# Performance work log

Measured on AMD Instinct MI355X. Metric: run time of the kernel, lower is better.

The kernel has to match this reference:

```python
"""Hybrid bidirectional encoder trunk (DEPTH layers) applied to two request groups with shared weights.

Per layer:
  h = RMSNorm(x)
  one combined input projection h @ w_in -> [NA q,k,v | retention q,k,v,g | branch gate logits A,R]
  branch A: 2-D neighbourhood attention on the 64-wide token grid (8x16 clamped window, learned 2-D relative bias)
  branch R: bidirectional multi-scale retention (chunkwise recurrent, one scan per direction, per-head GroupNorm, swish gate)
  each branch projected to D_MODEL, merged by per-channel sigmoid gates from h, then one output projection; residual add
  h = RMSNorm(x); gated MLP with centred depthwise conv (width 3) between up-projection and activation; residual add
Final RMSNorm.

Inputs : x_prompt (BATCH, SEQ, D_MODEL), x_sample (DEC_BATCH, DEC_SEQ, D_MODEL), weights stacked over DEPTH.
Outputs: (y_prompt (BATCH, SEQ, D_MODEL), y_sample (DEC_BATCH, DEC_SEQ, D_MODEL)).
"""
import jax, jax.numpy as jnp
from jax import lax
import numpy as np

D_MODEL = 1024
BATCH = 16
SEQ = 4096
DEPTH = 4
DEC_BATCH = 1
DEC_SEQ = 16384

GRID_W = 64
NA_HEADS = 8
NA_HEAD_DIM = 64
NA_WIDTH = NA_HEADS * NA_HEAD_DIM
NA_WH = 8
NA_WW = 16
RET_HEADS = 4
RET_QK_DIM = 128
RET_V_DIM = 256
RET_QK_WIDTH = RET_HEADS * RET_QK_DIM
RET_V_WIDTH = RET_HEADS * RET_V_DIM
RET_CHUNK = 128
ROPE_BASE = 10000.0
D_FF = 2816
CONV_WIDTH = 3
EPS = 1e-6
SPLIT_SIZES = (NA_WIDTH, NA_WIDTH, NA_WIDTH,
               RET_QK_WIDTH, RET_QK_WIDTH, RET_V_WIDTH, RET_V_WIDTH,
               D_MODEL, D_MODEL)
D_IN = sum(SPLIT_SIZES)


def rms_norm(x, g):
    xf = x.astype(jnp.float32)
    y = xf * lax.rsqrt(jnp.mean(xf * xf, axis=-1, keepdims=True) + EPS)
    return (y * g.astype(jnp.float32)).astype(x.dtype)


def rope_tables(seq_len):
    inv_freq = ROPE_BASE ** (-jnp.arange(0, RET_QK_DIM, 2, dtype=jnp.float32) / RET_QK_DIM)
    ang = jnp.arange(seq_len, dtype=jnp.float32)[:, None] * inv_freq[None, :]
    return jnp.cos(ang)[:, None, :], jnp.sin(ang)[:, None, :]


def apply_rope(x, cos, sin):
    x1, x2 = jnp.split(x, 2, axis=-1)
    return jnp.concatenate([x1 * cos - x2 * sin, x1 * sin + x2 * cos], axis=-1)


def neighborhood_attention(q, k, v, rel_bias):
    """q,k,v: (B, S, H, dh); rel_bias: (H, 2*NA_WH-1, 2*NA_WW-1). Returns (B, S, H*dh)."""
    B, S, H, dh = q.shape
    rows = S // GRID_W
    wh = min(NA_WH, rows)
    scale = dh ** -0.5
    q = q.reshape(B, rows, GRID_W, H, dh)
    k = k.reshape(B, rows, GRID_W, H, dh)
    v = v.reshape(B, rows, GRID_W, H, dh)
    col = np.arange(GRID_W)
    col_start = np.clip(col - NA_WW // 2, 0, GRID_W - NA_WW)
    col_idx = col_start[:, None] + np.arange(NA_WW)[None, :]
    col_bias_idx = (col_idx - col[:, None]) + (NA_WW - 1)

    def one_row(r):
        rs = jnp.clip(r - wh // 2, 0, rows - wh)
        q_r = lax.dynamic_index_in_dim(q, r, axis=1, keepdims=False)
        k_band = lax.dynamic_slice_in_dim(k, rs, wh, axis=1)
        v_band = lax.dynamic_slice_in_dim(v, rs, wh, axis=1)
        k_win = k_band[:, :, col_idx]
        v_win = v_band[:, :, col_idx]
        s = jnp.einsum('bqhd,bwqchd->bhqwc', q_r, k_win).astype(jnp.float32) * scale
        row_bias_idx = (rs + jnp.arange(wh) - r) + (NA_WH - 1)
        bias = rel_bias[:, row_bias_idx[:, None, None], col_bias_idx[None, :, :]]
        s = s + jnp.transpose(bias, (0, 2, 1, 3)).astype(jnp.float32)[None]
        p = jax.nn.softmax(s.reshape(B, H, GRID_W, wh * NA_WW), axis=-1)
        p = p.reshape(B, H, GRID_W, wh, NA_WW).astype(v.dtype)
        return jnp.einsum('bhqwc,bwqchd->bqhd', p, v_win)

    out = lax.map(one_row, jnp.arange(rows))
    return jnp.transpose(out, (1, 0, 2, 3, 4)).reshape(B, S, H * dh)


def retention_scan(q, k, v, log_gamma, inclusive):
    """Chunkwise recurrent retention, one direction.
    q,k: (B,H,S,dk), v: (B,H,S,dv) float32; log_gamma: (H,). Returns (B,H,S,dv)."""
    B, H, S, dk = q.shape
    dv = v.shape[-1]
    C = RET_CHUNK
    N = S // C
    qc = jnp.transpose(q.reshape(B, H, N, C, dk), (2, 0, 1, 3, 4))
    kc = jnp.transpose(k.reshape(B, H, N, C, dk), (2, 0, 1, 3, 4))
    vc = jnp.transpose(v.reshape(B, H, N, C, dv), (2, 0, 1, 3, 4))
    idx = jnp.arange(C, dtype=jnp.float32)
    diff = idx[:, None] - idx[None, :]
    mask = diff >= 0 if inclusive else diff > 0
    lg = log_gamma[:, None, None]
    d_intra = jnp.where(mask[None], jnp.exp(jnp.maximum(diff, 0.0)[None] * lg), 0.0)
    q_decay = jnp.exp((idx + 1.0)[None, :] * log_gamma[:, None])[None, :, :, None]
    k_decay = jnp.exp((C - 1.0 - idx)[None, :] * log_gamma[:, None])[None, :, :, None]
    chunk_decay = jnp.exp(C * log_gamma)[None, :, None, None]

    def step(state, inp):
        q_i, k_i, v_i = inp
        intra = jnp.einsum('bhid,bhjd->bhij', q_i, k_i) * d_intra[None]
        o = jnp.einsum('bhij,bhjv->bhiv', intra, v_i) + \
            jnp.einsum('bhid,bhdv->bhiv', q_i * q_decay, state)
        state = state * chunk_decay + jnp.einsum('bhjd,bhjv->bhdv', k_i * k_decay, v_i)
        return state, o

    state0 = jnp.zeros((B, H, dk, dv), jnp.float32)
    _, o = lax.scan(step, state0, (qc, kc, vc))
    return jnp.transpose(o, (1, 2, 0, 3, 4)).reshape(B, H, S, dv)


def bidirectional_retention(q, k, v, lg_fwd, lg_bwd):
    """q,k: (B,S,H,dk), v: (B,S,H,dv) float32 -> (B,H,S,dv).
    Decay matrix: gamma_f^(n-m) for m<=n, gamma_b^(m-n) for m>n."""
    q = jnp.transpose(q, (0, 2, 1, 3))
    k = jnp.transpose(k, (0, 2, 1, 3))
    v = jnp.transpose(v, (0, 2, 1, 3))
    fwd = retention_scan(q, k, v, lg_fwd, True)
    bwd = retention_scan(q[:, :, ::-1], k[:, :, ::-1], v[:, :, ::-1], lg_bwd, False)[:, :, ::-1]
    return fwd + bwd


def head_group_norm(o, g):
    mu = jnp.mean(o, axis=-1, keepdims=True)
    var = jnp.mean(jnp.square(o - mu), axis=-1, keepdims=True)
    y = (o - mu) * lax.rsqrt(var + EPS)
    B, H, S, dv = o.shape
    y = jnp.transpose(y, (0, 2, 1, 3)).reshape(B, S, H * dv)
    return y * g.astype(jnp.float32)


def centred_depthwise_conv(u, w):
    up = jnp.pad(u, ((0, 0), (1, 1), (0, 0)))
    return up[:, :-2] * w[0] + up[:, 1:-1] * w[1] + up[:, 2:] * w[2]


def trunk(x, norm_mix_g, w_in, na_rel_bias, ret_decay_fwd, ret_decay_bwd, ret_norm_g,
          w_branch_attn, w_branch_ret, w_out, norm_ffn_g, w_up, ffn_conv_w, w_down, norm_final_g):
    B, S, _ = x.shape
    cos, sin = rope_tables(S)
    split_at = np.cumsum(SPLIT_SIZES)[:-1].tolist()
    for l in range(DEPTH):
        h = rms_norm(x, norm_mix_g[l])
        proj = h @ w_in[l]
        na_q, na_k, na_v, r_q, r_k, r_v, r_g, gate_a, gate_r = jnp.split(proj, split_at, axis=-1)
        a = neighborhood_attention(na_q.reshape(B, S, NA_HEADS, NA_HEAD_DIM),
                                   na_k.reshape(B, S, NA_HEADS, NA_HEAD_DIM),
                                   na_v.reshape(B, S, NA_HEADS, NA_HEAD_DIM),
                                   na_rel_bias[l])
        rq = apply_rope(r_q.astype(jnp.float32).reshape(B, S, RET_HEADS, RET_QK_DIM), cos, sin)
        rk = apply_rope(r_k.astype(jnp.float32).reshape(B, S, RET_HEADS, RET_QK_DIM), cos, sin) * (RET_QK_DIM ** -0.5)
        rv = r_v.astype(jnp.float32).reshape(B, S, RET_HEADS, RET_V_DIM)
        ro = bidirectional_retention(rq, rk, rv,
                                     jax.nn.log_sigmoid(ret_decay_fwd[l].astype(jnp.float32)),
                                     jax.nn.log_sigmoid(ret_decay_bwd[l].astype(jnp.float32)))
        ro = (jax.nn.silu(r_g.astype(jnp.float32)) * head_group_norm(ro, ret_norm_g[l])).astype(x.dtype)
        y_a = a @ w_branch_attn[l]
        y_r = ro @ w_branch_ret[l]
        mixed = jax.nn.sigmoid(gate_a) * y_a + jax.nn.sigmoid(gate_r) * y_r
        x = x + mixed @ w_out[l]
        h = rms_norm(x, norm_ffn_g[l])
        u = centred_depthwise_conv(h @ w_up[l], ffn_conv_w[l])
        gate, val = jnp.split(u, 2, axis=-1)
        x = x + (jax.nn.gelu(gate) * val) @ w_down[l]
    return rms_norm(x, norm_final_g)


def setup_inputs(seed: int = 0) -> dict:
    key = jax.random.key(seed)
    ks = jax.random.split(key, 16)
    f32 = jnp.float32

    def nrm(k, shape, scale):
        return jax.random.normal(k, shape, f32) * scale

    base_decay = jnp.log(2.0 ** (5.0 + jnp.arange(RET_HEADS, dtype=f32)) - 1.0)
    return {
        "x_prompt": nrm(ks[0], (BATCH, SEQ, D_MODEL), 1.0),
        "x_sample": nrm(ks[1], (DEC_BATCH, DEC_SEQ, D_MODEL), 1.0),
        "norm_mix_g": 1.0 + nrm(ks[2], (DEPTH, D_MODEL), 0.02),
        "w_in": nrm(ks[3], (DEPTH, D_MODEL, D_IN), D_MODEL ** -0.5),
        "na_rel_bias": nrm(ks[4], (DEPTH, NA_HEADS, 2 * NA_WH - 1, 2 * NA_WW - 1), 0.1),
        "ret_decay_fwd": base_decay[None, :] + nrm(ks[5], (DEPTH, RET_HEADS), 0.1),
        "ret_decay_bwd": base_decay[None, :] + nrm(ks[6], (DEPTH, RET_HEADS), 0.1),
        "ret_norm_g": 1.0 + nrm(ks[7], (DEPTH, RET_V_WIDTH), 0.02),
        "w_branch_attn": nrm(ks[8], (DEPTH, NA_WIDTH, D_MODEL), NA_WIDTH ** -0.5),
        "w_branch_ret": nrm(ks[9], (DEPTH, RET_V_WIDTH, D_MODEL), RET_V_WIDTH ** -0.5),
        "w_out": nrm(ks[10], (DEPTH, D_MODEL, D_MODEL), D_MODEL ** -0.5),
        "norm_ffn_g": 1.0 + nrm(ks[11], (DEPTH, D_MODEL), 0.02),
        "w_up": nrm(ks[12], (DEPTH, D_MODEL, 2 * D_FF), D_MODEL ** -0.5),
        "ffn_conv_w": nrm(ks[13], (DEPTH, CONV_WIDTH, 2 * D_FF), CONV_WIDTH ** -0.5),
        "w_down": nrm(ks[14], (DEPTH, D_FF, D_MODEL), D_FF ** -0.5),
        "norm_final_g": 1.0 + nrm(ks[15], (D_MODEL,), 0.02),
    }


def reference(x_prompt, x_sample, norm_mix_g, w_in, na_rel_bias, ret_decay_fwd, ret_decay_bwd,
              ret_norm_g, w_branch_attn, w_branch_ret, w_out, norm_ffn_g, w_up, ffn_conv_w,
              w_down, norm_final_g):
    y_prompt = trunk(x_prompt, norm_mix_g, w_in, na_rel_bias, ret_decay_fwd, ret_decay_bwd, ret_norm_g,
                     w_branch_attn, w_branch_ret, w_out, norm_ffn_g, w_up, ffn_conv_w, w_down, norm_final_g)
    y_sample = trunk(x_sample, norm_mix_g, w_in, na_rel_bias, ret_decay_fwd, ret_decay_bwd, ret_norm_g,
                     w_branch_attn, w_branch_ret, w_out, norm_ffn_g, w_up, ffn_conv_w, w_down, norm_final_g)
    return (y_prompt, y_sample)
```

## Files before the change

### kernel.hip

```cpp
#include <hip/hip_runtime.h>
#include <hip/hip_cooperative_groups.h>
#include <cstdio>
namespace cg = cooperative_groups;

#define LAS __attribute__((address_space(3)))
typedef unsigned short bf16_t;
typedef short bf16x8 __attribute__((ext_vector_type(8)));
typedef short bf16x4 __attribute__((ext_vector_type(4)));
typedef float f32x4 __attribute__((ext_vector_type(4)));
typedef float f32x16 __attribute__((ext_vector_type(16)));
typedef unsigned u32x4 __attribute__((ext_vector_type(4)));
typedef unsigned u32x2 __attribute__((ext_vector_type(2)));

constexpr int D = 1024, MG = 16384, NPROJ = 5120, NPT = 2048, DFF = 2816, DFF2 = 5632, DEPTH = 4, NGROUPS = 5, DIN = 6656;
constexpr float EPS = 1e-6f;
constexpr int NTHREADS = 512;
constexpr int LDS_RSTD_OFF = 131072 + 1024;
constexpr int LDS_BYTES = 131072 + 1024 + 12288;

constexpr size_t WS_CTL = 0;
constexpr size_t WS_LG2 = 32768;
constexpr size_t WS_ROWSS1 = 262144;
constexpr size_t WS_ROWSS2 = WS_ROWSS1 + (size_t)2 * MG * 16 * 4;
constexpr size_t WS_COSN = WS_ROWSS2 + (size_t)2 * MG * 16 * 4;
constexpr size_t TAB_BYTES = (size_t)16384 * 64 * 4;
constexpr size_t WS_SINN = WS_COSN + TAB_BYTES;
constexpr size_t WS_COST = WS_SINN + TAB_BYTES;
constexpr size_t WS_SINT = WS_COST + TAB_BYTES;
constexpr size_t WS_W = WS_SINT + TAB_BYTES;
constexpr size_t W_IN_OFF = 0;
constexpr size_t W_A_OFF = W_IN_OFF + (size_t)7168 * 1024 * 2;
constexpr size_t W_R_OFF = W_A_OFF + (size_t)1024 * 512 * 2;
constexpr size_t W_O_OFF = W_R_OFF + (size_t)1024 * 1024 * 2;
constexpr size_t W_UP_OFF = W_O_OFF + (size_t)1024 * 1024 * 2;
constexpr size_t W_D_OFF = W_UP_OFF + (size_t)5632 * 1024 * 2;
constexpr size_t W_LAYER = W_D_OFF + (size_t)1024 * 2816 * 2;
constexpr size_t WS_XB = WS_W + W_LAYER * DEPTH;
constexpr size_t WS_S = WS_XB + (size_t)2 * MG * D * 2;
constexpr size_t WS_PROJ = WS_S;
constexpr size_t WS_PROJT = WS_PROJ + (size_t)MG * NPROJ * 2;
constexpr size_t WS_A = WS_PROJT + (size_t)NPT * MG * 2;
constexpr size_t WS_MIXED = WS_A + (size_t)MG * 1536 * 2;
constexpr size_t WS_STLOC = WS_MIXED + (size_t)MG * D * 2;
constexpr size_t WS_ST = WS_STLOC + (size_t)128 * 4 * 2 * 32768 * 2;
constexpr size_t WS_MIX_END = WS_ST + (size_t)128 * 4 * 2 * 32768 * 2;
constexpr size_t WS_U = WS_S;
constexpr size_t WS_ACT = WS_U + (size_t)2 * MG * DFF2 * 2;
constexpr size_t WS_FFN_END = WS_ACT + (size_t)2 * MG * DFF * 2;
constexpr size_t WS_END = WS_MIX_END > WS_FFN_END ? WS_MIX_END : WS_FFN_END;
static_assert(WS_END <= ((size_t)1 << 30), "workspace over 1 GiB");

struct Params {
    const float* x_prompt; const float* x_sample; const float* norm_mix_g; const float* w_in; const float* na_rel_bias;
    const float* dec_f; const float* dec_b; const float* ret_norm_g; const float* w_ba; const float* w_br; const float* w_out;
    const float* norm_ffn_g; const float* w_up; const float* conv_w; const float* w_down; const float* norm_final_g;
    float* out; unsigned char* ws;
};

typedef __bf16 bf16v2_t __attribute__((ext_vector_type(2)));
typedef float f32v2_t __attribute__((ext_vector_type(2)));
__device__ __forceinline__ unsigned cvt_pk_bf16(float lo, float hi) { const f32v2_t v = {lo, hi}; const bf16v2_t r = __builtin_convertvector(v, bf16v2_t); return __builtin_bit_cast(unsigned, r); }
__device__ __forceinline__ float bf_lo(unsigned w) { return __uint_as_float(w << 16); }
__device__ __forceinline__ float bf_hi(unsigned w) { return __uint_as_float(w & 0xffff0000u); }
__device__ __forceinline__ float bf2f(bf16_t b) { return __uint_as_float(((unsigned)b) << 16); }
__device__ __forceinline__ float sigmoidf_(float x) { return __builtin_amdgcn_rcpf(1.0f + __expf(-x)); }
__device__ __forceinline__ void unpack8(const u32x4 w, float* f) { f[0] = bf_lo(w.x); f[1] = bf_hi(w.x); f[2] = bf_lo(w.y); f[3] = bf_hi(w.y); f[4] = bf_lo(w.z); f[5] = bf_hi(w.z); f[6] = bf_lo(w.w); f[7] = bf_hi(w.w); }
__device__ __forceinline__ u32x4 pack8(const float* f) { u32x4 w; w.x = cvt_pk_bf16(f[0], f[1]); w.y = cvt_pk_bf16(f[2], f[3]); w.z = cvt_pk_bf16(f[4], f[5]); w.w = cvt_pk_bf16(f[6], f[7]); return w; }
__device__ __forceinline__ f32x16 mfma32(bf16x8 a, bf16x8 b, f32x16 c) { return __builtin_amdgcn_mfma_f32_32x32x16_bf16(a, b, c, 0, 0, 0); }
__device__ __forceinline__ int otid() { int t = threadIdx.x; asm volatile("" : "+v"(t)); return t; }
__device__ __forceinline__ int ogrid() { int g = gridDim.x; asm volatile("" : "+s"(g)); return g; }
__device__ __forceinline__ f32x16 zero16() { return (f32x16){0.f, 0.f, 0.f, 0.f, 0.f, 0.f, 0.f, 0.f, 0.f, 0.f, 0.f, 0.f, 0.f, 0.f, 0.f, 0.f}; }
__device__ __forceinline__ float sum16(const float* p) { const f32x4 a = *(const f32x4*)p, b = *(const f32x4*)(p + 4), c = *(const f32x4*)(p + 8), d = *(const f32x4*)(p + 12); const f32x4 t = (a + b) + (c + d); return (t[0] + t[1]) + (t[2] + t[3]); }
__device__ __forceinline__ float shx(float v, int m, int lane) { return __int_as_float(__builtin_amdgcn_ds_bpermute((lane ^ m) << 2, __float_as_int(v))); }
__device__ __forceinline__ float wave_sum(float v, int lane) { v += shx(v, 32, lane); v += shx(v, 16, lane); v += shx(v, 8, lane); v += shx(v, 4, lane); v += shx(v, 2, lane); v += shx(v, 1, lane); return v; }

namespace pg8 {
constexpr int BM = 256, BK = 64, HALF = 128, HTB = HALF * BK * 2, STAGE_BYTES = 8 * HTB, NXCD = 8, WGM = 8;
__host__ __device__ __forceinline__ int lds_byte(int r, int c) { const int st = (r >> 4) * 2 + (c >> 5), rr = r & 15, cc = c & 31, ob = rr * 64 + cc * 2; return st * 1024 + (ob ^ (((ob >> 9) & 1) << 5)); }
__host__ __device__ __forceinline__ void stage_rc(int b, int& R, int& C) { const int st = b / 1024, sb = b % 1024, swz = sb ^ (((sb >> 9) & 1) << 5); R = (st >> 1) * 16 + swz / 64; C = (st & 1) * 32 + (swz % 64) / 2; }
__host__ __device__ __forceinline__ int perm32(int rho) { const int n = rho >> 4, i = rho & 15; return 8 * (i >> 2) + 4 * n + (i & 3); }
struct Unit { int pm, pn, idx, kind; };
struct Gemm { const bf16_t* A; const bf16_t* Bt; int M, N, K; };
struct StaticOrder {
    int nM, nN, nwg, G, c;
    __host__ __device__ void init(int M, int N, int G_, int c_) { nM = M / BM; nN = N / BM; nwg = nM * nN; G = G_; c = c_; }
    __host__ __device__ bool next(int i, Unit& u) const { return at((long)i * G + c, u); }
    __host__ __device__ bool at(long L, Unit& u) const {
        if (L >= nwg) return false;
        u.kind = 0;
        int wgid = (int)L; { const int q = nwg / NXCD, r = nwg % NXCD, xcd = wgid % NXCD, off = wgid / NXCD; wgid = (xcd < r ? xcd * (q + 1) : r * (q + 1) + (xcd - r) * q) + off; }
        const int nig = WGM * nN, gid = wgid / nig, fm = gid * WGM, gsz = (nM - fm) < WGM ? (nM - fm) : WGM;
        u.pm = fm + ((wgid % nig) % gsz); u.pn = (wgid % nig) / gsz; return true;
    }
    __device__ __forceinline__ void a_ready(const Unit&) const {}
    __device__ __forceinline__ void done(const Unit&) const {}
    __device__ __forceinline__ const char* abase(const Gemm& g, const Unit& u, size_t tstep) const { return (const char*)g.A + (size_t)u.pm * tstep; }
    __device__ __forceinline__ const char* bbase(const Gemm& g, const Unit& u, size_t tstep) const { return (const char*)g.Bt + (size_t)u.pn * tstep; }
};
struct P1Order {
    StaticOrder s0, s1; int G, c; const bf16_t* wt2;
    __device__ void init(int G_, int c_, const bf16_t* wt2_) { s0.init(MG, NPROJ, G_, c_); s1.init(NPT, MG, G_, c_); G = G_; c = c_; wt2 = wt2_; }
    __device__ bool next(int i, Unit& u) const { const long L = (long)i * G + c; if (L < 1280) return s0.at(L, u); if (!s1.at(L - 1280, u)) return false; u.kind = 1; return true; }
    __device__ __forceinline__ void a_ready(const Unit&) const {}
    __device__ __forceinline__ void done(const Unit&) const {}
    __device__ __forceinline__ const char* abase(const Gemm& g, const Unit& u, size_t tstep) const { return (u.kind ? (const char*)wt2 : (const char*)g.A) + (size_t)u.pm * tstep; }
    __device__ __forceinline__ const char* bbase(const Gemm& g, const Unit& u, size_t tstep) const { return (u.kind ? (const char*)g.A : (const char*)g.Bt) + (size_t)u.pn * tstep; }
};

template <class Epi, class Sched>
__device__ __forceinline__ void gemm_phase(LAS unsigned char* lds, const Gemm g, const Sched& S, const Epi& E) {
    const int tid = otid(), wid = __builtin_amdgcn_readfirstlane(tid >> 6), lane = tid & 63, wr = wid >> 2, wc = wid & 3, fr = lane & 15, fq = lane >> 4;
    const int K = g.K, nt = K / BK;
    unsigned voffA[2], voffB[2];
#pragma unroll
    for (int i = 0; i < 2; ++i) { int R, C; stage_rc(tid * 16 + i * 8192, R, C); const int Rb = Epi::PERM ? ((R & ~31) + perm32(R & 31)) : R;
        voffA[i] = (unsigned)(R * K + C) * 2u; voffB[i] = (unsigned)(Rb * K + C) * 2u; }
    const size_t kstep = (size_t)(BK * 2);
    const size_t hstep = (size_t)HALF * K * 2;
    const size_t tstep = 2 * hstep;
    const unsigned ldsw = (unsigned)wid * 1024u;
    const int aoff = lds_byte(wr * 64 + fr, fq * 8), boff = lds_byte(wc * 32 + fr, fq * 8);
#define PG8_SA(b, h) (((b) * 2 + (h)) * HTB)
#define PG8_SB(b, h) ((4 + (b) * 2 + (h)) * HTB)
#define PG8_STAGE(bufoff, gbase, voff) do { _Pragma("unroll") for (int _i = 0; _i < 2; ++_i) \
        __builtin_amdgcn_global_load_lds((const unsigned*)((const char*)(gbase) + (voff)[_i]), (LAS unsigned*)(lds + (bufoff) + ldsw + _i * 8192), 16, 0, 0); } while (0)
#define PG8_LDA(dst, b, h) do { _Pragma("unroll") for (int m = 0; m < 4; ++m) _Pragma("unroll") for (int k = 0; k < 2; ++k) dst[m][k] = *(const LAS bf16x8*)(lds + PG8_SA(b, h) + aoff + m * 2048 + k * 1024); } while (0)
#define PG8_LDB(dst, b, h) do { _Pragma("unroll") for (int n = 0; n < 2; ++n) _Pragma("unroll") for (int k = 0; k < 2; ++k) dst[n][k] = *(const LAS bf16x8*)(lds + PG8_SB(b, h) + boff + n * 2048 + k * 1024); } while (0)
#define PG8_MMA(ai, bj, At, Bt) do { __builtin_amdgcn_s_setprio(1); _Pragma("unroll") for (int m = 0; m < 4; ++m) _Pragma("unroll") for (int n = 0; n < 2; ++n) _Pragma("unroll") for (int k = 0; k < 2; ++k) \
        acc[ai][bj][m][n] = __builtin_amdgcn_mfma_f32_16x16x32_bf16(Bt[n][k], At[m][k], acc[ai][bj][m][n], 0, 0, 0); __builtin_amdgcn_s_setprio(0); } while (0)
#define PG8_WAIT_V(n) asm volatile("s_waitcnt vmcnt(" #n ")" ::: "memory")
#define PG8_WAIT_L(n) asm volatile("s_waitcnt lgkmcnt(" #n ")" ::: "memory")
#define PG8_BAR __builtin_amdgcn_s_barrier()
// ... 131 lines not shown
                    if (addsrc) { float af[8]; unpack8(*(const u32x4*)(addsrc + (size_t)row * D + col), af);
#pragma unroll
                        for (int j = 0; j < 8; ++j) r[j] += af[j]; }
                    *(u32x4*)(O + (size_t)row * D + col) = pack8(r); } }
    }
};
struct EpiMerge {
    static constexpr bool PERM = true; static constexpr int MID = 8;
    const bf16_t* ga; const bf16_t* gr; bf16_t* O;
    __device__ __forceinline__ void mid(f32x4 (&acc)[2][2][4][2], const Unit& u, int wr, int wc, int fr, int fq) const {
        const int row0 = u.pm * BM + wr * 64 + fr, col0 = u.pn * BM + wc * 32 + 8 * fq;
#pragma unroll
        for (int ai = 0; ai < 2; ++ai)
#pragma unroll
            for (int m = 0; m < 4; ++m) { int row = row0 + ai * HALF + m * 16; asm volatile("" : "+v"(row));
#pragma unroll
                for (int bj = 0; bj < 2; ++bj) { const size_t off = (size_t)row * NPROJ + col0 + bj * HALF;
                    float fa[8], fb[8]; unpack8(*(const u32x4*)(ga + off), fa); unpack8(*(const u32x4*)(gr + off), fb);
#pragma unroll
                    for (int j = 0; j < 8; ++j) { const float rt = (1.0f + __builtin_amdgcn_exp2f(fb[j] * -1.4426950408889634f)) * __builtin_amdgcn_rcpf(1.0f + __builtin_amdgcn_exp2f(fa[j] * -1.4426950408889634f));
                        if (j < 4) acc[ai][bj][m][0][j] *= rt; else acc[ai][bj][m][1][j - 4] *= rt; } }
                asm volatile("" ::: "memory"); }
    }
    __device__ __forceinline__ void operator()(const f32x4 (&acc)[2][2][4][2], const Unit& u, int wr, int wc, int fr, int fq) const {
        const int row0 = u.pm * BM + wr * 64 + fr, col0 = u.pn * BM + wc * 32 + 8 * fq;
#pragma unroll
        for (int ai = 0; ai < 2; ++ai)
#pragma unroll
            for (int m = 0; m < 4; ++m) { const int row = row0 + ai * HALF + m * 16;
#pragma unroll
                for (int bj = 0; bj < 2; ++bj) { const int col = col0 + bj * HALF;
                    float gf[8], r[8]; unpack8(*(const u32x4*)(gr + (size_t)row * NPROJ + col), gf);
                    const f32x4 v0 = acc[ai][bj][m][0], v1 = acc[ai][bj][m][1];
#pragma unroll
                    for (int j = 0; j < 4; ++j) { r[j] = v0[j] * sigmoidf_(gf[j]); r[4 + j] = v1[j] * sigmoidf_(gf[4 + j]); }
                    *(u32x4*)(O + (size_t)row * D + col) = pack8(r); } }
    }
};
struct EpiResid {
    static constexpr bool PERM = true; static constexpr int MID = 0;
    bf16_t* xb; float* rowss;
    __device__ __forceinline__ void operator()(const f32x4 (&acc)[2][2][4][2], const Unit& u, int wr, int wc, int fr, int fq) const {
        const int row0 = u.pm * BM + wr * 64 + fr, col0 = u.pn * BM + wc * 32 + 8 * fq;
#pragma unroll
        for (int ai = 0; ai < 2; ++ai)
#pragma unroll
            for (int m = 0; m < 4; ++m) { const int row = row0 + ai * HALF + m * 16; float ss = 0.f;
#pragma unroll
                for (int bj = 0; bj < 2; ++bj) { const size_t off = (size_t)row * D + col0 + bj * HALF;
                    float b[8], r[8]; unpack8(*(const u32x4*)(xb + off), b);
                    const f32x4 v0 = acc[ai][bj][m][0], v1 = acc[ai][bj][m][1];
#pragma unroll
                    for (int j = 0; j < 4; ++j) { b[j] += v0[j]; b[4 + j] += v1[j]; }
                    const u32x4 w = pack8(b);
                    *(u32x4*)(xb + off) = w;
                    unpack8(w, r);
#pragma unroll
                    for (int j = 0; j < 8; ++j) ss += r[j] * r[j]; }
                { const int ln = fr + 16 * fq; ss += shx(ss, 16, ln); ss += shx(ss, 32, ln); }
                if (fq == 0) rowss[(size_t)row * 16 + u.pn * 4 + wc] = ss; }
    }
};
}

template <class Sched> __device__ __forceinline__ void fill_rstd(LAS float* rl, const float* rowss, const Sched& S, int by_col  ) {
    const int tid = otid();
    for (int e = tid; e < 12 * 256; e += NTHREADS) { pg8::Unit u; const int i = e >> 8;
        if (S.next(i, u)) { const bool bc = by_col < 0 ? (u.kind != 0) : (by_col != 0); const int r = (bc ? u.pn : u.pm) * 256 + (e & 255); rl[e] = rsqrtf(sum16(rowss + (size_t)r * 16) * (1.0f / 1024.0f) + EPS); } }
    __syncthreads();
}

__device__ __forceinline__ int win_srccol(int nd) {
    if (nd < 1024) return nd;
    if (nd < 1536) return 1536 + (nd - 1024);
    if (nd < 2048) return 2048 + (nd - 1536);
    if (nd < 3072) return 3584 + (nd - 2048);
    if (nd < 4096) return 4608 + (nd - 3072);
    if (nd < 5120) return 5632 + (nd - 4096);
    nd -= 5120;
    if (nd < 512) return 1024 + nd;
    if (nd < 1024) return 2048 + (nd - 512);
    return 2560 + (nd - 1024);
}
__device__ __forceinline__ void conv_tile(const float* __restrict__ src, int ld_src, int k0, int nsrc0, bf16_t* dst, int ldd, int ndst0, const float* gsc, LAS float* tile, int kdst0 = 0) {
    const int t = otid();
#pragma unroll
    for (int i = 0; i < 2; ++i) { const int r = (t >> 4) + 32 * i, c = (t & 15) * 4;
        const float4 v = *(const float4*)(src + (size_t)(k0 + r) * ld_src + nsrc0 + c);
        const float s = gsc ? gsc[k0 + r] : 1.0f;
        tile[r * 65 + c] = v.x * s; tile[r * 65 + c + 1] = v.y * s; tile[r * 65 + c + 2] = v.z * s; tile[r * 65 + c + 3] = v.w * s; }
    __syncthreads();
    { const int n = t >> 3, k8 = (t & 7) * 8; float f[8];
#pragma unroll
      for (int j = 0; j < 8; ++j) f[j] = tile[(k8 + j) * 65 + n];
      *(u32x4*)(dst + (size_t)(ndst0 + n) * ldd + kdst0 + k0 + k8) = pack8(f); }
    __syncthreads();
}
__device__ __forceinline__ void phase_prologue(const Params& P, LAS unsigned char* lds) {
    LAS float* tile = (LAS float*)lds;
    constexpr int T_IN = 16 * 112, T_A = 8 * 16, T_R = 16 * 16, T_O = 16 * 16, T_UP = 16 * 88, T_D = 44 * 16, T_L = T_IN + T_A + T_R + T_O + T_UP + T_D;
    for (int job = blockIdx.x; job < T_L * DEPTH; job += ogrid()) {
        const int l = job / T_L; int r = job % T_L;
        unsigned char* wl = P.ws + WS_W + (size_t)l * W_LAYER;
        if (r < T_IN) { const int kt = r / 112, ntile = r % 112; conv_tile(P.w_in + (size_t)l * D * DIN, DIN, kt * 64, win_srccol(ntile * 64), (bf16_t*)(wl + W_IN_OFF), 1024, ntile * 64, P.norm_mix_g + l * D, tile); continue; }
        r -= T_IN;
        if (r < T_A) { const int kt = r / 16, ntile = r % 16; conv_tile(P.w_ba + (size_t)l * 512 * D, D, kt * 64, ntile * 64, (bf16_t*)(wl + W_A_OFF), 1536, ntile * 64, nullptr, tile, 0); continue; }
        r -= T_A;
        if (r < T_R) { const int kt = r / 16, ntile = r % 16; conv_tile(P.w_br + (size_t)l * D * D, D, kt * 64, ntile * 64, (bf16_t*)(wl + W_A_OFF), 1536, ntile * 64, nullptr, tile, 512); continue; }
        r -= T_R;
        if (r < T_O) { const int kt = r / 16, ntile = r % 16; conv_tile(P.w_out + (size_t)l * D * D, D, kt * 64, ntile * 64, (bf16_t*)(wl + W_O_OFF), 1024, ntile * 64, nullptr, tile); continue; }
        r -= T_O;
        if (r < T_UP) { const int kt = r / 88, ntile = r % 88; conv_tile(P.w_up + (size_t)l * D * DFF2, DFF2, kt * 64, ntile * 64, (bf16_t*)(wl + W_UP_OFF), 1024, ntile * 64, P.norm_ffn_g + l * D, tile); continue; }
        r -= T_UP;
        { const int kt = r / 16, ntile = r % 16; conv_tile(P.w_down + (size_t)l * DFF * D, D, kt * 64, ntile * 64, (bf16_t*)(wl + W_D_OFF), DFF, ntile * 64, nullptr, tile); }
    }
    if (blockIdx.x == 0 && otid() < DEPTH * 4) { const int i = otid(); float* tab = (float*)(P.ws + WS_LG2);
        tab[2 * i] = -log1pf(expf(-P.dec_f[i])) * 1.4426950408889634f; tab[2 * i + 1] = -log1pf(expf(-P.dec_b[i])) * 1.4426950408889634f; }
    float* cosN = (float*)(P.ws + WS_COSN); float* sinN = (float*)(P.ws + WS_SINN); float* cosT = (float*)(P.ws + WS_COST); float* sinT = (float*)(P.ws + WS_SINT);
    for (int idx = blockIdx.x * NTHREADS + otid(); idx < 16384 * 64; idx += ogrid() * NTHREADS) {
        const int pos = idx >> 6, i = idx & 63;
        const float invf = powf(10000.0f, -(float)i / 64.0f);
        const float ang = (float)pos * invf;
        const float c = cosf(ang), s = sinf(ang);
        cosN[idx] = c; sinN[idx] = s; cosT[(size_t)i * 16384 + pos] = c; sinT[(size_t)i * 16384 + pos] = s;
    }
}

__device__ __forceinline__ void phase_init(const float* __restrict__ xin, bf16_t* xb, float* rowss1, float* rowss2) {
    const int tid = otid(), lane = tid & 63, nw = ogrid() * 8;
    for (int row = blockIdx.x * 8 + (tid >> 6); row < MG; row += nw) {
        const float4* p = (const float4*)(xin + (size_t)row * D); float ss = 0.f;
#pragma unroll
        for (int i = 0; i < 4; ++i) { const float4 v = p[lane + 64 * i];
            u32x2 w; w.x = cvt_pk_bf16(v.x, v.y); w.y = cvt_pk_bf16(v.z, v.w); *(u32x2*)(xb + (size_t)row * D + (lane + 64 * i) * 4) = w;
            const float a0 = bf_lo(w.x), a1 = bf_hi(w.x), a2 = bf_lo(w.y), a3 = bf_hi(w.y); ss += a0 * a0 + a1 * a1 + a2 * a2 + a3 * a3; }
        ss = wave_sum(ss, lane);
        if (lane < 16) rowss1[(size_t)row * 16 + lane] = lane == 0 ? ss : 0.f;
    }
}
__device__ __forceinline__ void phase_final(const bf16_t* __restrict__ xb, float* xo, const float* rowss1, const float* __restrict__ gfin) {
    const int tid = otid(), lane = tid & 63, nw = ogrid() * 8;
    for (int row = blockIdx.x * 8 + (tid >> 6); row < MG; row += nw) {
        const float rs = rsqrtf(sum16(rowss1 + (size_t)row * 16) * (1.0f / 1024.0f) + EPS);
#pragma unroll
        for (int i = 0; i < 2; ++i) { const int c8 = (lane + 64 * i) * 8; float x[8]; unpack8(*(const u32x4*)(xb + (size_t)row * D + c8), x);
            const f32x4 g0 = *(const f32x4*)(gfin + c8), g1 = *(const f32x4*)(gfin + c8 + 4);
            *(f32x4*)(xo + (size_t)row * D + c8) = (f32x4){x[0] * rs * g0[0], x[1] * rs * g0[1], x[2] * rs * g0[2], x[3] * rs * g0[3]};
            *(f32x4*)(xo + (size_t)row * D + c8 + 4) = (f32x4){x[4] * rs * g1[0], x[5] * rs * g1[1], x[6] * rs * g1[2], x[7] * rs * g1[3]}; }
    }
}
__device__ __forceinline__ float gelu_tanh(float x) { const float t = fmaf(x * x, -0.10294324f, -2.30220819f);
    return x * __builtin_amdgcn_rcpf(1.0f + __builtin_amdgcn_exp2f(x * t)); }
__device__ __forceinline__ void phase_convact(const bf16_t* __restrict__ u, bf16_t* act, const float* __restrict__ cw  , int seqlen, int nrows) {
    const int gt = blockIdx.x * NTHREADS + otid(), nth = ogrid() * NTHREADS;
    int nr = nrows; asm volatile("" : "+s"(nr));
    const int ntask = (nr >> 3) * 352;
    for (int id = gt; id < ntask; id += nth) {
        const int tb = id / 352, c = (id % 352) * 8, t0 = tb * 8;
        const u32x4 z = (u32x4){0u, 0u, 0u, 0u};
        u32x4 g[10], v[10];
        const bool has_prev = (t0 & (seqlen - 1)) != 0, has_next = ((t0 + 8) & (seqlen - 1)) != 0;
#pragma unroll
        for (int r = 0; r < 10; ++r) { const bool ok = (r == 0) ? has_prev : ((r == 9) ? has_next : true);
            g[r] = z; v[r] = z;
            if (ok) { g[r] = *(const u32x4*)(u + (size_t)(t0 - 1 + r) * DFF2 + c); v[r] = *(const u32x4*)(u + (size_t)(t0 - 1 + r) * DFF2 + DFF + c); } }
        float wg[3][8], wv[3][8];
#pragma unroll
        for (int k = 0; k < 3; ++k) {
            const f32x4 a0 = *(const f32x4*)(cw + k * DFF2 + c), a1 = *(const f32x4*)(cw + k * DFF2 + c + 4);
            const f32x4 b0 = *(const f32x4*)(cw + k * DFF2 + DFF + c), b1 = *(const f32x4*)(cw + k * DFF2 + DFF + c + 4);
#pragma unroll
            for (int j = 0; j < 4; ++j) { wg[k][j] = a0[j]; wg[k][4 + j] = a1[j]; wv[k][j] = b0[j]; wv[k][4 + j] = b1[j]; } }
#pragma unroll
        for (int i = 0; i < 8; ++i) {
            float a[8], b[8], cc[8], r[8], gg[8], vv[8];
            unpack8(g[i], a); unpack8(g[i + 1], b); unpack8(g[i + 2], cc);
#pragma unroll
            for (int j = 0; j < 8; ++j) gg[j] = a[j] * wg[0][j] + b[j] * wg[1][j] + cc[j] * wg[2][j];
            unpack8(v[i], a); unpack8(v[i + 1], b); unpack8(v[i + 2], cc);
#pragma unroll
            for (int j = 0; j < 8; ++j) vv[j] = a[j] * wv[0][j] + b[j] * wv[1][j] + cc[j] * wv[2][j];
#pragma unroll
            for (int j = 0; j < 8; ++j) r[j] = gelu_tanh(gg[j]) * vv[j];
            *(u32x4*)(act + (size_t)(t0 + i) * DFF + c) = pack8(r);
        }
    }
}

constexpr int NA_LDS_WAVE = 12288;
struct NaFrags { bf16x8 k[4]; u32x2 v[2][2][2]; };
__device__ __forceinline__ void na_load(NaFrags& f, const bf16_t* __restrict__ proj, const bf16_t* __restrict__ projT, int ktok, int h, int c, int hh) {
    const bf16_t* kp = proj + (size_t)(ktok + c) * NPROJ + 512 + h * 64 + 8 * hh;
#pragma unroll
    for (int s = 0; s < 4; ++s) f.k[s] = *(const bf16x8*)(kp + 16 * s);
#pragma unroll
    for (int dt = 0; dt < 2; ++dt)
#pragma unroll
        for (int s2 = 0; s2 < 2; ++s2) { const bf16_t* vp = projT + (size_t)(h * 64 + dt * 32 + c) * MG + (ktok + 16 * s2 + 4 * hh);
// ... 281 lines not shown
#pragma unroll
        for (unsigned j = 0; j < 16; ++j) { const unsigned c = xb_ld(&bar[XB_XCNT(j)]); sum += c; cnt += (c > 0u) ? 1u : 0u; mine = (j == x) ? c : mine; }
        if (sum == G) break;
        __builtin_amdgcn_s_sleep(1);
        if ((++sp & 255u) == 0u) { if (xb_ld(&bar[XB_TMO])) break; if (sp > XB_SPIN_CAP) { atomicAdd(&bar[XB_TMO], 1u); break; } }
    }
    nloc = mine > 0u ? mine : 1u; nx = cnt > 0u ? cnt : 1u;
}
__device__ __forceinline__ void xcd_barrier(const XcdBarrier& b) {
    asm volatile("s_waitcnt vmcnt(0)" ::: "memory");
    __syncthreads();
    if (threadIdx.x == 0) {
        unsigned* bar = b.bar;
        __builtin_amdgcn_s_waitcnt(0);
        unsigned nloc = b.st[0], nx = b.st[1];
        if (nloc == 0u) { xcd_barrier_complete(bar, b.x, nloc, nx); b.st[0] = nloc; b.st[1] = nx; }
        const unsigned old = xb_add(&bar[XB_XSUB(b.x)], 1u);
        const unsigned gen = old / nloc;
        if (old + 1u == (gen + 1u) * nloc) {
            __builtin_amdgcn_fence(__ATOMIC_RELEASE, "agent");
            asm volatile("s_waitcnt vmcnt(0)" ::: "memory");
            const unsigned og = xb_add(&bar[XB_TOP], 1u);
            const unsigned tg = og / nx;
            if (og + 1u == (tg + 1u) * nx) xb_add(&bar[XB_TOPGEN], 1u);
            else XB_SPIN(xb_ld(&bar[XB_TOPGEN]) == tg, bar);
            __builtin_amdgcn_fence(__ATOMIC_ACQUIRE, "agent");
            xb_add(&bar[XB_XGEN(b.x)], 1u);
            asm volatile("s_waitcnt vmcnt(0)" ::: "memory");
        } else {
            XB_SPIN(xb_ld(&bar[XB_XGEN(b.x)]) == gen, bar);
            __builtin_amdgcn_fence(__ATOMIC_ACQUIRE, "agent");
            asm volatile("s_waitcnt vmcnt(0)" ::: "memory");
        }
    }
    __syncthreads();
}

__device__ __forceinline__ unsigned char* opq(unsigned char* p) { asm volatile("" : "+s"(p)); return p; }
#define WSP(T, off) ((T*)(opq(P.ws) + (off)))
#define XBAR() do { XcdBarrier _b; _b.bar = (unsigned*)(opq(P.ws) + WS_CTL); _b.x = (unsigned)__builtin_amdgcn_readfirstlane((int)xb_xcc_id()); _b.st = (volatile LAS unsigned*)(lds + 131072); xcd_barrier(_b); } while (0)
__global__ void __launch_bounds__(NTHREADS, 2) fwd_megakernel(Params P) {
    extern __shared__ __attribute__((aligned(16))) unsigned char lds_raw[];
    LAS unsigned char* lds = (LAS unsigned char*)lds_raw;
    cg::grid_group grid = cg::this_grid();
    const int G = ogrid(), bid = blockIdx.x;
    volatile LAS unsigned* xst = (volatile LAS unsigned*)(lds + 131072);
    if (threadIdx.x < 4) xst[threadIdx.x] = 0u;
    __syncthreads();
    (void)xcd_barrier_post((unsigned*)(P.ws + WS_CTL), xst);

    phase_prologue(P, lds);
    grid.sync();
    XBAR();

    for (int pr = 0; pr < 3; ++pr) {
        const int ngr = pr < 2 ? 2 : 1, g0 = 2 * pr, seqlen = pr < 2 ? 4096 : 16384, MM = ngr * MG;
        for (int gi = 0; gi < ngr; ++gi) { const int grp = g0 + gi;
            const float* xin = grp < 4 ? P.x_prompt + (size_t)grp * MG * D : P.x_sample;
            phase_init(xin, WSP(bf16_t, WS_XB) + (size_t)gi * MG * D, WSP(float, WS_ROWSS1) + (size_t)gi * MG * 16, WSP(float, WS_ROWSS2)); }
        XBAR();
        for (int l = 0; l < DEPTH; ++l) {
            const size_t wl = WS_W + (size_t)l * W_LAYER;
            for (int gi = 0; gi < ngr; ++gi) {
                const size_t xoff = (size_t)gi * MG * D, roff = (size_t)gi * MG * 16;
                { pg8::Gemm g{WSP(bf16_t, WS_XB) + xoff, WSP(const bf16_t, wl + W_IN_OFF), MG, NPROJ, D};
                  pg8::P1Order S; S.init(G, bid, WSP(const bf16_t, wl + W_IN_OFF + (size_t)NPROJ * D * 2));
                  LAS float* rl = (LAS float*)(lds + LDS_RSTD_OFF); fill_rstd(rl, WSP(float, WS_ROWSS1) + roff, S, -1);
                  pg8::EpiP1 E{pg8::EpiRowScale{WSP(bf16_t, WS_PROJ), NPROJ, rl}, pg8::EpiColScale{WSP(bf16_t, WS_PROJT), MG, rl}}; pg8::gemm_phase(lds, g, S, E); }
                XBAR();
                { { const int tid = otid(), wv = __builtin_amdgcn_readfirstlane(tid >> 6), ln = tid & 63;
                    for (int it = bid * 8 + wv; it < 2048; it += G * 8) na_item(WSP(bf16_t, WS_PROJ), WSP(bf16_t, WS_PROJT), WSP(bf16_t, WS_A), P.na_rel_bias + (size_t)l * 8 * 465, it, seqlen, lds, wv, ln);
                    __syncthreads(); }
                  for (int it = bid; it < 512; it += G) { const int h = it & 3;
                      const float* tab = WSP(const float, WS_LG2) + (l * 4 + h) * 2; const float lgf2 = tab[0], lgb2 = tab[1];
                      r1_item(WSP(bf16_t, WS_PROJT), WSP(bf16_t, WS_STLOC), WSP(float, WS_COST), WSP(float, WS_SINT), lgf2, lgb2, it, seqlen, lds); } }
                XBAR();
                phase_scan(WSP(bf16_t, WS_STLOC), WSP(bf16_t, WS_ST), P.dec_f + l * 4, P.dec_b + l * 4, seqlen);
                XBAR();
                for (int it = bid; it < 512; it += G) { const int h = it & 3;
                    const float* tab = WSP(const float, WS_LG2) + (l * 4 + h) * 2; const float lgf2 = tab[0], lgb2 = tab[1];
                    r3_item(WSP(bf16_t, WS_PROJ), WSP(bf16_t, WS_PROJT), WSP(bf16_t, WS_ST), WSP(bf16_t, WS_A), WSP(float, WS_COSN), WSP(float, WS_SINN), P.ret_norm_g + (size_t)l * 1024, lgf2, lgb2, it, seqlen, lds); }
                XBAR();
                { pg8::Gemm g{WSP(bf16_t, WS_A), WSP(const bf16_t, wl + W_A_OFF), MG, D, 1536}; pg8::StaticOrder S; S.init(MG, D, G, bid);
                  pg8::EpiMerge E{WSP(bf16_t, WS_PROJ) + 3072, WSP(bf16_t, WS_PROJ) + 4096, WSP(bf16_t, WS_MIXED)}; pg8::gemm_phase(lds, g, S, E); }
                XBAR();
                { pg8::Gemm g{WSP(bf16_t, WS_MIXED), WSP(const bf16_t, wl + W_O_OFF), MG, D, D}; pg8::StaticOrder S; S.init(MG, D, G, bid);
                  pg8::EpiResid E{WSP(bf16_t, WS_XB) + xoff, WSP(float, WS_ROWSS2) + roff}; pg8::gemm_phase(lds, g, S, E); }
                XBAR();
            }
            { pg8::Gemm g{WSP(bf16_t, WS_XB), WSP(const bf16_t, wl + W_UP_OFF), MM, DFF2, D}; pg8::StaticOrder S; S.init(MM, DFF2, G, bid);
              LAS float* rl = (LAS float*)(lds + LDS_RSTD_OFF); fill_rstd(rl, WSP(float, WS_ROWSS2), S, 0);
              pg8::EpiRowScale E{WSP(bf16_t, WS_U), DFF2, rl}; pg8::gemm_phase(lds, g, S, E); }
            XBAR();
            phase_convact(WSP(bf16_t, WS_U), WSP(bf16_t, WS_ACT), P.conv_w + (size_t)l * 3 * DFF2, seqlen, MM);
            XBAR();
            { pg8::Gemm g{WSP(bf16_t, WS_ACT), WSP(const bf16_t, wl + W_D_OFF), MM, D, DFF}; pg8::StaticOrder S; S.init(MM, D, G, bid);
              pg8::EpiResid E{WSP(bf16_t, WS_XB), WSP(float, WS_ROWSS1)}; pg8::gemm_phase(lds, g, S, E); }
            XBAR();
        }
        for (int gi = 0; gi < ngr; ++gi) { const int grp = g0 + gi;
            phase_final(WSP(bf16_t, WS_XB) + (size_t)gi * MG * D, P.out + (size_t)grp * MG * D, WSP(float, WS_ROWSS1) + (size_t)gi * MG * 16, P.norm_final_g); }
        XBAR();
    }
}

extern "C" void kernel_launch(void* const* d_in, const int* in_sizes, int n_in, void* d_out, int out_size, void* d_ws, size_t ws_size, hipStream_t stream) {
    static int grid_blocks = 0;
    if (grid_blocks == 0) {
        if (n_in != 16 || ws_size < WS_END) { fprintf(stderr, "kernel_launch: unexpected n_in %d or ws_size %zu (< %zu)\n", n_in, ws_size, (size_t)WS_END); grid_blocks = -1; return; }
        int dev = 0, cus = 0, per_cu = 0;
        hipGetDevice(&dev);
        hipDeviceGetAttribute(&cus, hipDeviceAttributeMultiprocessorCount, dev);
        if (hipFuncSetAttribute((const void*)fwd_megakernel, hipFuncAttributeMaxDynamicSharedMemorySize, LDS_BYTES) != hipSuccess) { fprintf(stderr, "kernel_launch: hipFuncSetAttribute failed\n"); grid_blocks = -1; return; }
        hipOccupancyMaxActiveBlocksPerMultiprocessor(&per_cu, (const void*)fwd_megakernel, NTHREADS, LDS_BYTES);
        if (per_cu < 1) { fprintf(stderr, "kernel_launch: occupancy query says %d blocks per CU\n", per_cu); per_cu = 1; }
        (void)hipGetLastError();
        grid_blocks = cus;
    }
    if (grid_blocks < 0) return;
    if (hipMemsetAsync((char*)d_ws + WS_CTL, 0, 16384, stream) != hipSuccess) { fprintf(stderr, "kernel_launch: memset of barrier words failed\n"); return; }
    Params p{};
    p.x_prompt = (const float*)d_in[0]; p.x_sample = (const float*)d_in[1]; p.norm_mix_g = (const float*)d_in[2]; p.w_in = (const float*)d_in[3]; p.na_rel_bias = (const float*)d_in[4];
    p.dec_f = (const float*)d_in[5]; p.dec_b = (const float*)d_in[6]; p.ret_norm_g = (const float*)d_in[7]; p.w_ba = (const float*)d_in[8]; p.w_br = (const float*)d_in[9]; p.w_out = (const float*)d_in[10];
    p.norm_ffn_g = (const float*)d_in[11]; p.w_up = (const float*)d_in[12]; p.conv_w = (const float*)d_in[13]; p.w_down = (const float*)d_in[14]; p.norm_final_g = (const float*)d_in[15];
    p.out = (float*)d_out; p.ws = (unsigned char*)d_ws;
    void* args[] = {&p};
    hipError_t e = hipLaunchCooperativeKernel((const void*)fwd_megakernel, dim3(grid_blocks), dim3(NTHREADS), args, LDS_BYTES, stream);
    if (e != hipSuccess) fprintf(stderr, "kernel_launch: cooperative launch failed: %s (grid %d)\n", hipGetErrorString(e), grid_blocks);
}
```

Before: 18.31 ms.

## Prefetch weight-conversion tiles and batch output projection across both groups

The weight conversion prologue now loads the next tile's global data into registers before it transposes and stores the current tile, so the global loads overlap the LDS work. The merged-branch output is written into a new two-group buffer, letting the w_out GEMM with residual run once over both groups (MM rows) instead of once per group inside the group loop. That removes one grid barrier per group per layer and gives the GEMM a bigger M for better tile balance, at the cost of extra workspace and higher register pressure in the prologue.

```diff
diff --git a/kernel.hip b/kernel.hip
--- a/kernel.hip
+++ b/kernel.hip
@@ -47,7 +47,8 @@
 constexpr size_t WS_U = WS_S;
 constexpr size_t WS_ACT = WS_U + (size_t)2 * MG * DFF2 * 2;
 constexpr size_t WS_FFN_END = WS_ACT + (size_t)2 * MG * DFF * 2;
-constexpr size_t WS_END = WS_MIX_END > WS_FFN_END ? WS_MIX_END : WS_FFN_END;
+constexpr size_t WS_MIXED2 = WS_MIX_END > WS_FFN_END ? WS_MIX_END : WS_FFN_END;
+constexpr size_t WS_END = WS_MIXED2 + (size_t)2 * MG * D * 2;
 static_assert(WS_END <= ((size_t)1 << 30), "workspace over 1 GiB");
 
 struct Params {
@@ -345,38 +346,52 @@
     if (nd < 1024) return 2048 + (nd - 512);
     return 2560 + (nd - 1024);
 }
-__device__ __forceinline__ void conv_tile(const float* __restrict__ src, int ld_src, int k0, int nsrc0, bf16_t* dst, int ldd, int ndst0, const float* gsc, LAS float* tile, int kdst0 = 0) {
-    const int t = otid();
+struct TileJob { const float* src; const float* gsc; bf16_t* dst; int ld_src, k0, nsrc0, ldd, ndst0, kdst0; };
+__device__ __forceinline__ TileJob tile_job(const Params& P, int job) {
+    constexpr int T_IN = 16 * 112, T_A = 8 * 16, T_R = 16 * 16, T_O = 16 * 16, T_UP = 16 * 88, T_D = 44 * 16, T_L = T_IN + T_A + T_R + T_O + T_UP + T_D;
+    const int l = job / T_L; int r = job % T_L;
+    unsigned char* wl = P.ws + WS_W + (size_t)l * W_LAYER;
+    TileJob j;
+    if (r < T_IN) { const int kt = r / 112, nt = r % 112; j = TileJob{P.w_in + (size_t)l * D * DIN, P.norm_mix_g + l * D, (bf16_t*)(wl + W_IN_OFF), DIN, kt * 64, win_srccol(nt * 64), 1024, nt * 64, 0}; return j; }
+    r -= T_IN;
+    if (r < T_A) { const int kt = r / 16, nt = r % 16; j = TileJob{P.w_ba + (size_t)l * 512 * D, nullptr, (bf16_t*)(wl + W_A_OFF), D, kt * 64, nt * 64, 1536, nt * 64, 0}; return j; }
+    r -= T_A;
+    if (r < T_R) { const int kt = r / 16, nt = r % 16; j = TileJob{P.w_br + (size_t)l * D * D, nullptr, (bf16_t*)(wl + W_A_OFF), D, kt * 64, nt * 64, 1536, nt * 64, 512}; return j; }
+    r -= T_R;
+    if (r < T_O) { const int kt = r / 16, nt = r % 16; j = TileJob{P.w_out + (size_t)l * D * D, nullptr, (bf16_t*)(wl + W_O_OFF), D, kt * 64, nt * 64, 1024, nt * 64, 0}; return j; }
+    r -= T_O;
+    if (r < T_UP) { const int kt = r / 88, nt = r % 88; j = TileJob{P.w_up + (size_t)l * D * DFF2, P.norm_ffn_g + l * D, (bf16_t*)(wl + W_UP_OFF), DFF2, kt * 64, nt * 64, 1024, nt * 64, 0}; return j; }
+    r -= T_UP;
+    { const int kt = r / 16, nt = r % 16; j = TileJob{P.w_down + (size_t)l * DFF * D, nullptr, (bf16_t*)(wl + W_D_OFF), D, kt * 64, nt * 64, DFF, nt * 64, 0}; return j; }
+}
+struct TileRegs { float4 v[2]; float s[2]; };
+__device__ __forceinline__ void tile_load(TileRegs& tr, const TileJob& j, int t) {
 #pragma unroll
     for (int i = 0; i < 2; ++i) { const int r = (t >> 4) + 32 * i, c = (t & 15) * 4;
-        const float4 v = *(const float4*)(src + (size_t)(k0 + r) * ld_src + nsrc0 + c);
-        const float s = gsc ? gsc[k0 + r] : 1.0f;
-        tile[r * 65 + c] = v.x * s; tile[r * 65 + c + 1] = v.y * s; tile[r * 65 + c + 2] = v.z * s; tile[r * 65 + c + 3] = v.w * s; }
+        tr.v[i] = *(const float4*)(j.src + (size_t)(j.k0 + r) * j.ld_src + j.nsrc0 + c);
+        tr.s[i] = j.gsc ? j.gsc[j.k0 + r] : 1.0f; }
+}
+__device__ __forceinline__ void tile_store(const TileRegs& tr, const TileJob& j, int t, LAS float* tile) {
+#pragma unroll
+    for (int i = 0; i < 2; ++i) { const int r = (t >> 4) + 32 * i, c = (t & 15) * 4; const float sc = tr.s[i];
+        tile[r * 65 + c] = tr.v[i].x * sc; tile[r * 65 + c + 1] = tr.v[i].y * sc; tile[r * 65 + c + 2] = tr.v[i].z * sc; tile[r * 65 + c + 3] = tr.v[i].w * sc; }
     __syncthreads();
     { const int n = t >> 3, k8 = (t & 7) * 8; float f[8];
 #pragma unroll
-      for (int j = 0; j < 8; ++j) f[j] = tile[(k8 + j) * 65 + n];
-      *(u32x4*)(dst + (size_t)(ndst0 + n) * ldd + kdst0 + k0 + k8) = pack8(f); }
+      for (int jj = 0; jj < 8; ++jj) f[jj] = tile[(k8 + jj) * 65 + n];
+      *(u32x4*)(j.dst + (size_t)(j.ndst0 + n) * j.ldd + j.kdst0 + j.k0 + k8) = pack8(f); }
     __syncthreads();
 }
 __device__ __forceinline__ void phase_prologue(const Params& P, LAS unsigned char* lds) {
     LAS float* tile = (LAS float*)lds;
-    constexpr int T_IN = 16 * 112, T_A = 8 * 16, T_R = 16 * 16, T_O = 16 * 16, T_UP = 16 * 88, T_D = 44 * 16, T_L = T_IN + T_A + T_R + T_O + T_UP + T_D;
-    for (int job = blockIdx.x; job < T_L * DEPTH; job += ogrid()) {
-        const int l = job / T_L; int r = job % T_L;
-        unsigned char* wl = P.ws + WS_W + (size_t)l * W_LAYER;
-        if (r < T_IN) { const int kt = r / 112, ntile = r % 112; conv_tile(P.w_in + (size_t)l * D * DIN, DIN, kt * 64, win_srccol(ntile * 64), (bf16_t*)(wl + W_IN_OFF), 1024, ntile * 64, P.norm_mix_g + l * D, tile); continue; }
-        r -= T_IN;
-        if (r < T_A) { const int kt = r / 16, ntile = r % 16; conv_tile(P.w_ba + (size_t)l * 512 * D, D, kt * 64, ntile * 64, (bf16_t*)(wl + W_A_OFF), 1536, ntile * 64, nullptr, tile, 0); continue; }
-        r -= T_A;
-        if (r < T_R) { const int kt = r / 16, ntile = r % 16; conv_tile(P.w_br + (size_t)l * D * D, D, kt * 64, ntile * 64, (bf16_t*)(wl + W_A_OFF), 1536, ntile * 64, nullptr, tile, 512); continue; }
-        r -= T_R;
-        if (r < T_O) { const int kt = r / 16, ntile = r % 16; conv_tile(P.w_out + (size_t)l * D * D, D, kt * 64, ntile * 64, (bf16_t*)(wl + W_O_OFF), 1024, ntile * 64, nullptr, tile); continue; }
-        r -= T_O;
-        if (r < T_UP) { const int kt = r / 88, ntile = r % 88; conv_tile(P.w_up + (size_t)l * D * DFF2, DFF2, kt * 64, ntile * 64, (bf16_t*)(wl + W_UP_OFF), 1024, ntile * 64, P.norm_ffn_g + l * D, tile); continue; }
-        r -= T_UP;
-        { const int kt = r / 16, ntile = r % 16; conv_tile(P.w_down + (size_t)l * DFF * D, D, kt * 64, ntile * 64, (bf16_t*)(wl + W_D_OFF), DFF, ntile * 64, nullptr, tile); }
-    }
+    constexpr int NJOBS = (16 * 112 + 8 * 16 + 16 * 16 + 16 * 16 + 16 * 88 + 44 * 16) * DEPTH;
+    { const int t = otid(), G = ogrid();
+      int job = blockIdx.x;
+      if (job < NJOBS) { TileJob jc = tile_job(P, job); TileRegs rc; tile_load(rc, jc, t);
+          while (true) { const int jn = job + G; const bool more = jn < NJOBS;
+              TileJob jx = jc; TileRegs rx = rc; if (more) { jx = tile_job(P, jn); tile_load(rx, jx, t); }
+              tile_store(rc, jc, t, tile);
+              if (!more) break; jc = jx; rc = rx; job = jn; } } }
     if (blockIdx.x == 0 && otid() < DEPTH * 4) { const int i = otid(); float* tab = (float*)(P.ws + WS_LG2);
         tab[2 * i] = -log1pf(expf(-P.dec_f[i])) * 1.4426950408889634f; tab[2 * i + 1] = -log1pf(expf(-P.dec_b[i])) * 1.4426950408889634f; }
     float* cosN = (float*)(P.ws + WS_COSN); float* sinN = (float*)(P.ws + WS_SINN); float* cosT = (float*)(P.ws + WS_COST); float* sinT = (float*)(P.ws + WS_SINT);
@@ -824,12 +839,12 @@
                     r3_item(WSP(bf16_t, WS_PROJ), WSP(bf16_t, WS_PROJT), WSP(bf16_t, WS_ST), WSP(bf16_t, WS_A), WSP(float, WS_COSN), WSP(float, WS_SINN), P.ret_norm_g + (size_t)l * 1024, lgf2, lgb2, it, seqlen, lds); }
                 XBAR();
                 { pg8::Gemm g{WSP(bf16_t, WS_A), WSP(const bf16_t, wl + W_A_OFF), MG, D, 1536}; pg8::StaticOrder S; S.init(MG, D, G, bid);
-                  pg8::EpiMerge E{WSP(bf16_t, WS_PROJ) + 3072, WSP(bf16_t, WS_PROJ) + 4096, WSP(bf16_t, WS_MIXED)}; pg8::gemm_phase(lds, g, S, E); }
-                XBAR();
-                { pg8::Gemm g{WSP(bf16_t, WS_MIXED), WSP(const bf16_t, wl + W_O_OFF), MG, D, D}; pg8::StaticOrder S; S.init(MG, D, G, bid);
-                  pg8::EpiResid E{WSP(bf16_t, WS_XB) + xoff, WSP(float, WS_ROWSS2) + roff}; pg8::gemm_phase(lds, g, S, E); }
+                  pg8::EpiMerge E{WSP(bf16_t, WS_PROJ) + 3072, WSP(bf16_t, WS_PROJ) + 4096, WSP(bf16_t, WS_MIXED2) + xoff}; pg8::gemm_phase(lds, g, S, E); }
                 XBAR();
             }
+            { pg8::Gemm g{WSP(bf16_t, WS_MIXED2), WSP(const bf16_t, wl + W_O_OFF), MM, D, D}; pg8::StaticOrder S; S.init(MM, D, G, bid);
+              pg8::EpiResid E{WSP(bf16_t, WS_XB), WSP(float, WS_ROWSS2)}; pg8::gemm_phase(lds, g, S, E); }
+            XBAR();
             { pg8::Gemm g{WSP(bf16_t, WS_XB), WSP(const bf16_t, wl + W_UP_OFF), MM, DFF2, D}; pg8::StaticOrder S; S.init(MM, DFF2, G, bid);
               LAS float* rl = (LAS float*)(lds + LDS_RSTD_OFF); fill_rstd(rl, WSP(float, WS_ROWSS2), S, 0);
               pg8::EpiRowScale E{WSP(bf16_t, WS_U), DFF2, rl}; pg8::gemm_phase(lds, g, S, E); }
```

New measurement: 18.26 ms. About the same (-0.2%).
